# Kernel tuning notes

Measured on AMD Instinct MI355X. Metric: run time of the kernel, lower is better.

Reference implementation:

```python
"""One post-norm DeepNorm layer of a chunk-causal streaming encoder with two parallel token mixers.

Sublayer 1 (token mixing): one combined input projection of x (B,S,D) yields q/k/v for
8 stick-breaking heads, q/k/v for 8 chunked relative-bias attention heads and two D-wide
per-channel gate logits. Each branch is projected back to D, the branches are merged by
sigmoid gates, then one output projection.  x1 = LayerNorm(alpha*x + mix(x)).
Sublayer 2 (channel mixing): squared-ReLU MLP.  x2 = LayerNorm(alpha*x1 + mlp(x1)).

Inputs: x (BATCH, SEQ, D_MODEL) float32 plus parameters. Output: (BATCH, SEQ, D_MODEL).
"""
import jax, jax.numpy as jnp
from jax import lax
import numpy as np

D_MODEL = 1024
BATCH = 8
SEQ = 4096
DEPTH = 1

CHUNK = 64
SB_HEADS = 8
SB_HEAD_DIM = D_MODEL // 16
SB_WIDTH = SB_HEADS * SB_HEAD_DIM
CA_HEADS = 8
CA_HEAD_DIM = D_MODEL // 16
CA_WIDTH = CA_HEADS * CA_HEAD_DIM
CA_PREV_CHUNKS = 8
CA_BAND = (CA_PREV_CHUNKS + 1) * CHUNK
REL_CLIP = 256
Q_BLOCK = 128
D_FF = 4 * D_MODEL
DEEPNORM_ALPHA = (2.0 * DEPTH) ** 0.25
DEEPNORM_BETA = (8.0 * DEPTH) ** -0.25
LN_EPS = 1e-5
IN_COLS = 3 * SB_WIDTH + 3 * CA_WIDTH + 2 * D_MODEL


def _layer_norm(x, g, b):
    xf = x.astype(jnp.float32)
    mu = jnp.mean(xf, axis=-1, keepdims=True)
    var = jnp.mean(jnp.square(xf - mu), axis=-1, keepdims=True)
    y = (xf - mu) * lax.rsqrt(var + LN_EPS) * g.astype(jnp.float32) + b.astype(jnp.float32)
    return y.astype(x.dtype)


def _stick_breaking(q, k, v):
    """q,k,v: (B,S,H,dh). A[t,s] = beta_ts * prod_{s<j<t} (1-beta_tj), s<t strictly."""
    b, s_len, h, dh = q.shape
    scale = dh ** -0.5
    qh = q.transpose(0, 2, 1, 3)
    kh = k.transpose(0, 2, 1, 3)
    vh = v.transpose(0, 2, 1, 3).astype(jnp.float32)
    outs = []
    for i in range(s_len // Q_BLOCK):
        start = i * Q_BLOCK
        end = start + Q_BLOCK
        z = jnp.einsum('bhqd,bhkd->bhqk', qh[:, :, start:end], kh[:, :, :end],
                       preferred_element_type=jnp.float32) * scale
        t_pos = start + jnp.arange(Q_BLOCK)[:, None]
        s_pos = jnp.arange(end)[None, :]
        strict = s_pos < t_pos
        log_keep = jnp.where(strict, jax.nn.log_sigmoid(-z), 0.0)
        between = lax.cumsum(log_keep, axis=3, reverse=True) - log_keep
        a = jnp.where(strict, jnp.exp(jax.nn.log_sigmoid(z) + between), 0.0)
        outs.append(jnp.einsum('bhqk,bhkd->bqhd', a, vh[:, :, :end]))
    o = jnp.concatenate(outs, axis=1)
    return o.reshape(b, s_len, h * dh).astype(q.dtype)


def _rel_index():
    """(CHUNK, CA_BAND) index into the clipped relative-bias table; same for every chunk."""
    i = np.arange(CHUNK)[:, None]
    kk = np.arange(CA_BAND)[None, :]
    dist = (CA_PREV_CHUNKS - kk // CHUNK) * CHUNK + i - kk % CHUNK
    return np.clip(dist, -REL_CLIP, REL_CLIP) + REL_CLIP


def _chunk_attention(q, k, v, rel_bias):
    """q,k,v: (B,S,H,dh). Each frame attends to its own chunk and the previous 8 chunks."""
    b, s_len, h, dh = q.shape
    n_chunks = s_len // CHUNK
    scale = dh ** -0.5
    pad = ((0, 0), (CA_PREV_CHUNKS, 0), (0, 0), (0, 0), (0, 0))
    qc = q.reshape(b, n_chunks, CHUNK, h, dh)
    kc = jnp.pad(k.reshape(b, n_chunks, CHUNK, h, dh), pad)
    vc = jnp.pad(v.reshape(b, n_chunks, CHUNK, h, dh), pad)
    band = jnp.arange(n_chunks)[:, None] + jnp.arange(CA_PREV_CHUNKS + 1)[None, :]
    kb = kc[:, band].reshape(b, n_chunks, CA_BAND, h, dh)
    vb = vc[:, band].reshape(b, n_chunks, CA_BAND, h, dh).astype(jnp.float32)
    scores = jnp.einsum('bcqhd,bckhd->bhcqk', qc, kb,
                        preferred_element_type=jnp.float32) * scale
    bias = rel_bias.astype(jnp.float32)[:, _rel_index()]
    valid = jnp.repeat(band >= CA_PREV_CHUNKS, CHUNK, axis=1)
    scores = jnp.where(valid[None, None, :, None, :], scores + bias[:, None], -jnp.inf)
    p = jax.nn.softmax(scores, axis=-1)
    o = jnp.einsum('bhcqk,bckhd->bcqhd', p, vb)
    return o.reshape(b, s_len, h * dh).astype(q.dtype)


def setup_inputs(seed: int = 0) -> dict:
    key = jax.random.key(seed)
    ks = jax.random.split(key, 13)
    beta = DEEPNORM_BETA
    x = jax.random.normal(ks[0], (BATCH, SEQ, D_MODEL), jnp.float32)
    col_scale = jnp.concatenate([
        jnp.ones((2 * SB_WIDTH,), jnp.float32), jnp.full((SB_WIDTH,), beta, jnp.float32),
        jnp.ones((2 * CA_WIDTH,), jnp.float32), jnp.full((CA_WIDTH,), beta, jnp.float32),
        jnp.ones((2 * D_MODEL,), jnp.float32)])
    w_in = jax.random.normal(ks[1], (D_MODEL, IN_COLS), jnp.float32) * D_MODEL ** -0.5 * col_scale
    b_gate = 0.1 * jax.random.normal(ks[2], (2 * D_MODEL,), jnp.float32)
    w_sb_proj = jax.random.normal(ks[3], (SB_WIDTH, D_MODEL), jnp.float32) * SB_WIDTH ** -0.5 * beta
    w_ca_proj = jax.random.normal(ks[4], (CA_WIDTH, D_MODEL), jnp.float32) * CA_WIDTH ** -0.5 * beta
    rel_bias = 0.2 * jax.random.normal(ks[5], (CA_HEADS, 2 * REL_CLIP + 1), jnp.float32)
    w_out = jax.random.normal(ks[6], (D_MODEL, D_MODEL), jnp.float32) * D_MODEL ** -0.5 * beta
    ln1_g = 1.0 + 0.02 * jax.random.normal(ks[7], (D_MODEL,), jnp.float32)
    ln1_b = 0.02 * jax.random.normal(ks[8], (D_MODEL,), jnp.float32)
    w_mlp_in = jax.random.normal(ks[9], (D_MODEL, D_FF), jnp.float32) * D_MODEL ** -0.5 * beta
    w_mlp_out = jax.random.normal(ks[10], (D_FF, D_MODEL), jnp.float32) * D_FF ** -0.5 * beta
    ln2_g = 1.0 + 0.02 * jax.random.normal(ks[11], (D_MODEL,), jnp.float32)
    ln2_b = 0.02 * jax.random.normal(ks[12], (D_MODEL,), jnp.float32)
    return {"x": x, "w_in": w_in, "b_gate": b_gate, "w_sb_proj": w_sb_proj,
            "w_ca_proj": w_ca_proj, "rel_bias": rel_bias, "w_out": w_out,
            "ln1_g": ln1_g, "ln1_b": ln1_b, "w_mlp_in": w_mlp_in, "w_mlp_out": w_mlp_out,
            "ln2_g": ln2_g, "ln2_b": ln2_b}


def reference(x, w_in, b_gate, w_sb_proj, w_ca_proj, rel_bias, w_out,
              ln1_g, ln1_b, w_mlp_in, w_mlp_out, ln2_g, ln2_b):
    b, s_len, _ = x.shape
    for _layer in range(DEPTH):
        h = x @ w_in
        o = 0
        q_sb = h[..., o:o + SB_WIDTH]; o += SB_WIDTH
        k_sb = h[..., o:o + SB_WIDTH]; o += SB_WIDTH
        v_sb = h[..., o:o + SB_WIDTH]; o += SB_WIDTH
        q_ca = h[..., o:o + CA_WIDTH]; o += CA_WIDTH
        k_ca = h[..., o:o + CA_WIDTH]; o += CA_WIDTH
        v_ca = h[..., o:o + CA_WIDTH]; o += CA_WIDTH
        gate_logits = h[..., o:o + 2 * D_MODEL] + b_gate
        sb_shape = (b, s_len, SB_HEADS, SB_HEAD_DIM)
        ca_shape = (b, s_len, CA_HEADS, CA_HEAD_DIM)
        y_sb = _stick_breaking(q_sb.reshape(sb_shape), k_sb.reshape(sb_shape),
                               v_sb.reshape(sb_shape)) @ w_sb_proj
        y_ca = _chunk_attention(q_ca.reshape(ca_shape), k_ca.reshape(ca_shape),
                                v_ca.reshape(ca_shape), rel_bias) @ w_ca_proj
        gates = jax.nn.sigmoid(gate_logits.astype(jnp.float32))
        merged = (gates[..., :D_MODEL] * y_sb + gates[..., D_MODEL:] * y_ca).astype(x.dtype)
        x = _layer_norm(DEEPNORM_ALPHA * x + merged @ w_out, ln1_g, ln1_b)
        ff = jnp.square(jax.nn.relu(x @ w_mlp_in)) @ w_mlp_out
        x = _layer_norm(DEEPNORM_ALPHA * x + ff, ln2_g, ln2_b)
    return x
```

## Files before the change

### kernel.hip

```cpp
#include <hip/hip_runtime.h>
#include <hip/hip_cooperative_groups.h>
#include <cstdio>
#include <cstdint>
namespace cg = cooperative_groups;
constexpr int MTOK = 32768, DMODEL = 1024, SEQL = 4096, NBATCH = 8, NHEADS = 8, WIDTH = 512, DFF = 4096, NINC = 5120;
namespace pg8 {
#define PG8_LAS __attribute__((address_space(3)))
typedef unsigned short bf16_t;
typedef short bf16x8 __attribute__((ext_vector_type(8)));
typedef float f32x4 __attribute__((ext_vector_type(4)));
typedef unsigned u32x4 __attribute__((ext_vector_type(4)));
constexpr int BM = 256, BK = 64, HALF = 128, HTB = HALF * BK * 2  , STAGE_BYTES = 8 * HTB, NXCD = 8, WGM = 8;

__host__ __device__ __forceinline__ int lds_byte(int r, int c) { const int st = (r >> 4) * 2 + (c >> 5), rr = r & 15, cc = c & 31, ob = rr * 64 + cc * 2; return st * 1024 + (ob ^ (((ob >> 9) & 1) << 5)); }
__host__ __device__ __forceinline__ void stage_rc(int b, int& R, int& C) { const int st = b / 1024, sb = b % 1024, swz = sb ^ (((sb >> 9) & 1) << 5); R = (st >> 1) * 16 + swz / 64; C = (st & 1) * 32 + (swz % 64) / 2; }
__host__ __device__ __forceinline__ int perm32(int rho) { const int n = rho >> 4, i = rho & 15; return 8 * (i >> 2) + 4 * n + (i & 3); }

struct Unit { int pm, pn; };
struct Gemm { const bf16_t* A; const bf16_t* Bt; int M, N, K; };

struct StaticOrder {
    int nM, nN, nwg, G, c;
    __host__ __device__ void init(int M, int N, int G_, int c_) { nM = M / BM; nN = N / BM; nwg = nM * nN; G = G_; c = c_; }
    __host__ __device__ bool next(int i, Unit& u) const {
        const long L = (long)i * G + c; if (L >= nwg) return false;
        int wgid = (int)L; { const int q = nwg / NXCD, r = nwg % NXCD, xcd = wgid % NXCD, off = wgid / NXCD; wgid = (xcd < r ? xcd * (q + 1) : r * (q + 1) + (xcd - r) * q) + off; }
        const int nig = WGM * nN, gid = wgid / nig, fm = gid * WGM, gsz = (nM - fm) < WGM ? (nM - fm) : WGM;
        u.pm = fm + ((wgid % nig) % gsz); u.pn = (wgid % nig) / gsz; return true;
    }
    __device__ __forceinline__ void a_ready(const Unit&) const {}
    __device__ __forceinline__ void done(const Unit&) const {}
};
typedef float f32x2 __attribute__((ext_vector_type(2)));
typedef __bf16 bf16x2_t __attribute__((ext_vector_type(2)));
__device__ __forceinline__ unsigned cvt_pk_bf16(float lo, float hi) { f32x2 v = {lo, hi}; bf16x2_t b = __builtin_convertvector(v, bf16x2_t); return __builtin_bit_cast(unsigned, b); }
__device__ __forceinline__ float sigmoid_f(float v) { return __builtin_amdgcn_rcpf(1.0f + __expf(-v)); }

struct MergeOrder {
    StaticOrder so;
    __host__ __device__ bool next(int i, Unit& u) const { Unit b; if (!so.next(i >> 1, b)) return false; if (i & 1) { u.pm = b.pm + 128; u.pn = b.pn + 4; } else { u = b; } return true; }
    __device__ __forceinline__ void a_ready(const Unit&) const {}
    __device__ __forceinline__ void done(const Unit&) const {}
};

struct EpiIn {
    static constexpr bool PERM = true, AFTER_DRAIN = false;
    bf16_t* qkv;
    bf16_t* gates;
    const float* bgate;
    __device__ __forceinline__ void operator()(const f32x4 (&acc)[2][2][4][2], const Unit& u, int wr, int wc, int fr, int fq) const {
        const int pn = u.pn; const int row0 = u.pm * BM + wr * 64 + fr;
        if (pn < 12) {
            const int t = pn >> 1; bf16_t* base = qkv + (size_t)t * ((size_t)MTOK * 512);
            const int colt = (pn & 1) * 256 + wc * 32 + 8 * fq;
            if (t == 2 || t == 5) {
#pragma unroll
                for (int ai = 0; ai < 2; ++ai)
#pragma unroll
                    for (int m = 0; m < 4; ++m) { const int row = row0 + ai * HALF + m * 16; const int b = row >> 12, s = row & 4095;
                        bf16_t* p = base + ((size_t)(b * 512 + colt) * 4096 + s);
#pragma unroll
                        for (int bj = 0; bj < 2; ++bj)
#pragma unroll
                            for (int n = 0; n < 2; ++n) { const f32x4 v = acc[ai][bj][m][n]; const unsigned w0 = cvt_pk_bf16(v[0], v[1]), w1 = cvt_pk_bf16(v[2], v[3]);
                                bf16_t* pp = p + (size_t)(bj * HALF + 4 * n) * 4096;
                                pp[0] = (bf16_t)(w0 & 0xffffu); pp[4096] = (bf16_t)(w0 >> 16); pp[2 * 4096] = (bf16_t)(w1 & 0xffffu); pp[3 * 4096] = (bf16_t)(w1 >> 16); } }
            } else {
                const float sc = (t == 0 || t == 3) ? 0.125f : 1.0f;
#pragma unroll
                for (int ai = 0; ai < 2; ++ai)
#pragma unroll
                    for (int m = 0; m < 4; ++m) { bf16_t* rowp = base + (size_t)(row0 + ai * HALF + m * 16) * 512 + colt;
#pragma unroll
                        for (int bj = 0; bj < 2; ++bj) { const f32x4 v0 = acc[ai][bj][m][0] * sc, v1 = acc[ai][bj][m][1] * sc;
                            u32x4 w; w.x = cvt_pk_bf16(v0[0], v0[1]); w.y = cvt_pk_bf16(v0[2], v0[3]); w.z = cvt_pk_bf16(v1[0], v1[1]); w.w = cvt_pk_bf16(v1[2], v1[3]);
                            *(u32x4*)(rowp + bj * HALF) = w; } }
            }
        } else {
            const int gc0 = (pn - 12) * 256 + wc * 32 + 8 * fq;
            f32x4 bv[2][2];
#pragma unroll
            for (int bj = 0; bj < 2; ++bj)
#pragma unroll
                for (int n = 0; n < 2; ++n) bv[bj][n] = *(const f32x4*)(bgate + gc0 + bj * HALF + 4 * n);
#pragma unroll
            for (int ai = 0; ai < 2; ++ai)
#pragma unroll
                for (int m = 0; m < 4; ++m) { bf16_t* rowp = gates + (size_t)(row0 + ai * HALF + m * 16) * 2048 + gc0;
#pragma unroll
                    for (int bj = 0; bj < 2; ++bj) { const f32x4 v0 = acc[ai][bj][m][0] + bv[bj][0], v1 = acc[ai][bj][m][1] + bv[bj][1];
                        u32x4 w; w.x = cvt_pk_bf16(sigmoid_f(v0[0]), sigmoid_f(v0[1])); w.y = cvt_pk_bf16(sigmoid_f(v0[2]), sigmoid_f(v0[3]));
                        w.z = cvt_pk_bf16(sigmoid_f(v1[0]), sigmoid_f(v1[1])); w.w = cvt_pk_bf16(sigmoid_f(v1[2]), sigmoid_f(v1[3]));
                        *(u32x4*)(rowp + bj * HALF) = w; } }
        }
    }
};

struct EpiMerge {
    static constexpr bool PERM = true, AFTER_DRAIN = false;
    const bf16_t* gates; float* T; bf16_t* merged;
    __device__ __forceinline__ void operator()(const f32x4 (&acc)[2][2][4][2], const Unit& u, int wr, int wc, int fr, int fq) const {
        const bool ca = u.pm >= 128; const int pm = u.pm & 127, pn = u.pn & 3;
        const int row0 = pm * BM + wr * 64 + fr, col0 = pn * BM + wc * 32 + 8 * fq;
        const bf16_t* gb = gates + (ca ? 1024 : 0) + col0;
#pragma unroll
        for (int ai = 0; ai < 2; ++ai)
#pragma unroll
            for (int m = 0; m < 4; ++m) { const size_t row = (size_t)(row0 + ai * HALF + m * 16);
#pragma unroll
                for (int bj = 0; bj < 2; ++bj) {
                    const u32x4 gw = *(const u32x4*)(gb + row * 2048 + bj * HALF);
                    f32x4 g0, g1;
                    g0[0] = __uint_as_float(gw.x << 16); g0[1] = __uint_as_float(gw.x & 0xffff0000u); g0[2] = __uint_as_float(gw.y << 16); g0[3] = __uint_as_float(gw.y & 0xffff0000u);
                    g1[0] = __uint_as_float(gw.z << 16); g1[1] = __uint_as_float(gw.z & 0xffff0000u); g1[2] = __uint_as_float(gw.w << 16); g1[3] = __uint_as_float(gw.w & 0xffff0000u);
                    f32x4 v0 = acc[ai][bj][m][0] * g0, v1 = acc[ai][bj][m][1] * g1;
                    float* tp = T + row * 1024 + col0 + bj * HALF;
                    if (!ca) { *(f32x4*)tp = v0; *(f32x4*)(tp + 4) = v1; }
                    else { v0 += *(const f32x4*)tp; v1 += *(const f32x4*)(tp + 4);
                        u32x4 w; w.x = cvt_pk_bf16(v0[0], v0[1]); w.y = cvt_pk_bf16(v0[2], v0[3]); w.z = cvt_pk_bf16(v1[0], v1[1]); w.w = cvt_pk_bf16(v1[2], v1[3]);
                        *(u32x4*)(merged + row * 1024 + col0 + bj * HALF) = w; } } }
    }
};

struct EpiRes {
    static constexpr bool PERM = false, AFTER_DRAIN = false;
    const float* base; float* out; float alpha;
    __device__ __forceinline__ void operator()(const f32x4 (&acc)[2][2][4][2], const Unit& u, int wr, int wc, int fr, int fq) const {
        const int row0 = u.pm * BM + wr * 64 + fr, col0 = u.pn * BM + wc * 32 + 4 * fq;
#pragma unroll
        for (int ai = 0; ai < 2; ++ai)
#pragma unroll
            for (int m = 0; m < 4; ++m) { const size_t off = (size_t)(row0 + ai * HALF + m * 16) * 1024 + col0;
#pragma unroll
                for (int bj = 0; bj < 2; ++bj)
#pragma unroll
                    for (int n = 0; n < 2; ++n) { const f32x4 bs = *(const f32x4*)(base + off + bj * HALF + n * 16); *(f32x4*)(out + off + bj * HALF + n * 16) = bs * alpha + acc[ai][bj][m][n]; } }
    }
};

struct EpiRelu2 {
    static constexpr bool PERM = true, AFTER_DRAIN = false;
    bf16_t* O;
    __device__ __forceinline__ void operator()(const f32x4 (&acc)[2][2][4][2], const Unit& u, int wr, int wc, int fr, int fq) const {
        const int row0 = u.pm * BM + wr * 64 + fr, col0 = u.pn * BM + wc * 32 + 8 * fq;
#pragma unroll
        for (int ai = 0; ai < 2; ++ai)
#pragma unroll
            for (int m = 0; m < 4; ++m) { bf16_t* rowp = O + (size_t)(row0 + ai * HALF + m * 16) * DFF + col0;
#pragma unroll
                for (int bj = 0; bj < 2; ++bj) { f32x4 v0 = acc[ai][bj][m][0], v1 = acc[ai][bj][m][1];
#pragma unroll
                    for (int j = 0; j < 4; ++j) { const float a = fmaxf(v0[j], 0.f), b = fmaxf(v1[j], 0.f); v0[j] = a * a; v1[j] = b * b; }
                    u32x4 w; w.x = cvt_pk_bf16(v0[0], v0[1]); w.y = cvt_pk_bf16(v0[2], v0[3]); w.z = cvt_pk_bf16(v1[0], v1[1]); w.w = cvt_pk_bf16(v1[2], v1[3]);
                    *(u32x4*)(rowp + bj * HALF) = w; } }
    }
};

template <class Epi, class Sched, bool ALIGN_EPI = false, bool SP2 = false>
__device__ __forceinline__ void gemm_phase(PG8_LAS unsigned char* lds, const Gemm g, const Sched& S, const Epi& E) {
    const int tid = threadIdx.x, wid = __builtin_amdgcn_readfirstlane(tid >> 6), lane = tid & 63, wr = wid >> 2, wc = wid & 3, fr = lane & 15, fq = lane >> 4;
    const int K = g.K, nt = K / BK;
    unsigned voffA[2], voffB[2];
#pragma unroll
    for (int i = 0; i < 2; ++i) { int R, C; stage_rc(tid * 16 + i * 8192, R, C); const int Rb = Epi::PERM ? ((R & ~31) + perm32(R & 31)) : R;
        voffA[i] = (unsigned)(R * K + C) * 2u; voffB[i] = (unsigned)(Rb * K + C) * 2u; }
    const size_t kstep = (size_t)(BK * 2);
    const size_t hstep = (size_t)HALF * K * 2;
    const size_t tstep = 2 * hstep;
    const unsigned ldsw = (unsigned)wid * 1024u;
    const int aoff = lds_byte(wr * 64 + fr, fq * 8), boff = lds_byte(wc * 32 + fr, fq * 8);
#define PG8_SA(b, h) (((b) * 2 + (h)) * HTB)
#define PG8_SB(b, h) ((4 + (b) * 2 + (h)) * HTB)
#define PG8_STAGE(bufoff, gbase, voff) do { _Pragma("unroll") for (int _i = 0; _i < 2; ++_i) \
        __builtin_amdgcn_global_load_lds((const unsigned*)((const char*)(gbase) + (voff)[_i]), (PG8_LAS unsigned*)(lds + (bufoff) + ldsw + _i * 8192), 16, 0, 0); } while (0)
#define PG8_LDA(dst, b, h) do { _Pragma("unroll") for (int m = 0; m < 4; ++m) _Pragma("unroll") for (int k = 0; k < 2; ++k) dst[m][k] = *(const PG8_LAS bf16x8*)(lds + PG8_SA(b, h) + aoff + m * 2048 + k * 1024); } while (0)
#define PG8_LDB(dst, b, h) do { _Pragma("unroll") for (int n = 0; n < 2; ++n) _Pragma("unroll") for (int k = 0; k < 2; ++k) dst[n][k] = *(const PG8_LAS bf16x8*)(lds + PG8_SB(b, h) + boff + n * 2048 + k * 1024); } while (0)
#define PG8_MMA(ai, bj, At, Bt) do { __builtin_amdgcn_s_setprio(1); _Pragma("unroll") for (int m = 0; m < 4; ++m) _Pragma("unroll") for (int n = 0; n < 2; ++n) _Pragma("unroll") for (int k = 0; k < 2; ++k) \
        acc[ai][bj][m][n] = __builtin_amdgcn_mfma_f32_16x16x32_bf16(Bt[n][k], At[m][k], acc[ai][bj][m][n], 0, 0, 0); __builtin_amdgcn_s_setprio(0); } while (0)
#define PG8_WAIT_V(n) asm volatile("s_waitcnt vmcnt(" #n ")" ::: "memory")
#define PG8_WAIT_L(n) asm volatile("s_waitcnt lgkmcnt(" #n ")" ::: "memory")
#define PG8_BAR __builtin_amdgcn_s_barrier()
#define PG8_SCHED __builtin_amdgcn_sched_barrier(0)
    Unit cur, nxt; int ui = 0;
    if (!S.next(0, cur)) return;
    f32x4 acc[2][2][4][2];
#pragma unroll
    for (int a = 0; a < 2; ++a)
#pragma unroll
        for (int b = 0; b < 2; ++b)
#pragma unroll
            for (int m = 0; m < 4; ++m)
#pragma unroll
                for (int n = 0; n < 2; ++n) acc[a][b][m][n] = (f32x4){0.f, 0.f, 0.f, 0.f};
    bf16x8 At[4][2], B0[2][2], B1[2][2];
    const char* cA = (const char*)g.A + (size_t)cur.pm * tstep; const char* cB = (const char*)g.Bt + (size_t)cur.pn * tstep;
    S.a_ready(cur);
    if constexpr (SP2) {
        PG8_STAGE(PG8_SB(0, 0), cB, voffB); PG8_STAGE(PG8_SB(0, 1), cB + hstep, voffB); PG8_STAGE(PG8_SA(0, 0), cA, voffA); PG8_STAGE(PG8_SA(0, 1), cA + hstep, voffA);
        if (wr == 1) PG8_BAR;
        PG8_WAIT_V(2); PG8_BAR;
        PG8_STAGE(PG8_SB(1, 0), cB + kstep, voffB); PG8_STAGE(PG8_SA(1, 0), cA + kstep, voffA); PG8_STAGE(PG8_SB(1, 1), cB + hstep + kstep, voffB);
        PG8_WAIT_V(6); PG8_BAR;
    } else {
        PG8_STAGE(PG8_SB(0, 0), cB, voffB); PG8_STAGE(PG8_SA(0, 0), cA, voffA); PG8_STAGE(PG8_SB(0, 1), cB + hstep, voffB); PG8_STAGE(PG8_SA(0, 1), cA + hstep, voffA);
        if (wr == 1) PG8_BAR;
        PG8_WAIT_V(4); PG8_BAR;
        PG8_STAGE(PG8_SB(1, 0), cB + kstep, voffB); PG8_STAGE(PG8_SA(1, 0), cA + kstep, voffA); PG8_STAGE(PG8_SB(1, 1), cB + hstep + kstep, voffB);
        PG8_WAIT_V(6); PG8_BAR;
    }
    for (;;) {
        const bool has_next = S.next(ui + 1, nxt);
        const char* nA = has_next ? (const char*)g.A + (size_t)nxt.pm * tstep : cA; const char* nB = has_next ? (const char*)g.Bt + (size_t)nxt.pn * tstep : cB;
        for (int t = 0; t < nt; t += 2) {
            const bool last = (t == nt - 2);
            const char* a1 = cA + (size_t)(t + 1) * kstep;
            const char* a2 = last ? nA : cA + (size_t)(t + 2) * kstep; const char* b2 = last ? nB : cB + (size_t)(t + 2) * kstep;
            const char* a3 = a2 + kstep; const char* b3 = b2 + kstep;
            if (last && has_next) S.a_ready(nxt);
            if constexpr (SP2) {
            PG8_LDB(B0, 0, 0); PG8_LDB(B1, 0, 1); PG8_SCHED; PG8_LDA(At, 0, 0); PG8_STAGE(PG8_SA(1, 1), a1 + hstep, voffA);
            PG8_WAIT_V(8); PG8_WAIT_L(0); PG8_BAR; PG8_MMA(0, 0, At, B0); PG8_MMA(0, 1, At, B1); PG8_BAR; PG8_SCHED;
            PG8_LDA(At, 0, 1); PG8_STAGE(PG8_SB(0, 0), b2, voffB); PG8_STAGE(PG8_SB(0, 1), b2 + hstep, voffB); PG8_STAGE(PG8_SA(0, 0), a2, voffA);
            PG8_WAIT_V(8); PG8_WAIT_L(0); PG8_BAR; PG8_MMA(1, 0, At, B0); PG8_MMA(1, 1, At, B1); PG8_BAR; PG8_SCHED;
            PG8_LDB(B0, 1, 0); PG8_LDB(B1, 1, 1); PG8_SCHED; PG8_LDA(At, 1, 0); PG8_STAGE(PG8_SA(0, 1), a2 + hstep, voffA);
            PG8_WAIT_V(8); PG8_WAIT_L(0); PG8_BAR; PG8_MMA(0, 0, At, B0); PG8_MMA(0, 1, At, B1); PG8_BAR; PG8_SCHED;
            PG8_LDA(At, 1, 1); PG8_STAGE(PG8_SB(1, 0), b3, voffB); PG8_STAGE(PG8_SB(1, 1), b3 + hstep, voffB); PG8_STAGE(PG8_SA(1, 0), a3, voffA);
            PG8_WAIT_V(8); PG8_WAIT_L(0); PG8_BAR; PG8_MMA(1, 0, At, B0); PG8_MMA(1, 1, At, B1); PG8_BAR; PG8_SCHED;
            } else {
            PG8_LDB(B0, 0, 0); PG8_SCHED; PG8_LDA(At, 0, 0); PG8_STAGE(PG8_SA(1, 1), a1 + hstep, voffA);
            PG8_WAIT_L(8); PG8_BAR; PG8_WAIT_L(0); PG8_MMA(0, 0, At, B0); PG8_BAR; PG8_SCHED;
            PG8_LDB(B1, 0, 1); PG8_STAGE(PG8_SB(0, 0), b2, voffB);
            PG8_BAR; PG8_WAIT_L(0); PG8_MMA(0, 1, At, B1); PG8_BAR;
            PG8_LDA(At, 0, 1); PG8_STAGE(PG8_SA(0, 0), a2, voffA);
            PG8_BAR; PG8_WAIT_L(0); PG8_MMA(1, 0, At, B0); PG8_BAR; PG8_SCHED;
            PG8_STAGE(PG8_SB(0, 1), b2 + hstep, voffB);
            PG8_WAIT_V(6); PG8_BAR; PG8_MMA(1, 1, At, B1); PG8_BAR;
            PG8_LDB(B0, 1, 0); PG8_SCHED; PG8_LDA(At, 1, 0); PG8_STAGE(PG8_SA(0, 1), a2 + hstep, voffA);
            PG8_WAIT_L(8); PG8_BAR; PG8_WAIT_L(0); PG8_MMA(0, 0, At, B0); PG8_BAR; PG8_SCHED;
            PG8_LDB(B1, 1, 1); PG8_STAGE(PG8_SB(1, 0), b3, voffB);
            PG8_BAR; PG8_WAIT_L(0); PG8_MMA(0, 1, At, B1); PG8_BAR;
            PG8_LDA(At, 1, 1); PG8_STAGE(PG8_SA(1, 0), a3, voffA);
            PG8_BAR; PG8_WAIT_L(0); PG8_MMA(1, 0, At, B0); PG8_BAR; PG8_SCHED;
            PG8_STAGE(PG8_SB(1, 1), b3 + hstep, voffB);
            PG8_WAIT_V(6); PG8_BAR; PG8_MMA(1, 1, At, B1); PG8_BAR;
            }
        }
        if constexpr (ALIGN_EPI) { if (wr == 0) PG8_BAR; }
        if constexpr (!Epi::AFTER_DRAIN) { E(acc, cur, wr, wc, fr, fq); S.done(cur); }
        if (!has_next) break;
#pragma unroll
        for (int a = 0; a < 2; ++a)
#pragma unroll
            for (int b = 0; b < 2; ++b)
#pragma unroll
                for (int m = 0; m < 4; ++m)
#pragma unroll
                    for (int n = 0; n < 2; ++n) acc[a][b][m][n] = (f32x4){0.f, 0.f, 0.f, 0.f};
        cur = nxt; cA = nA; cB = nB; ++ui;
        if constexpr (ALIGN_EPI) { if (wr == 1) PG8_BAR; }
    }
    PG8_WAIT_V(0);
    if constexpr (!ALIGN_EPI) { if (wr == 0) PG8_BAR; }
    PG8_BAR;
    if constexpr (Epi::AFTER_DRAIN) { E.fused(acc, cur, wr, wc, fr, fq, lds, wid, lane); S.done(cur); }
#undef PG8_SA
#undef PG8_SB
#undef PG8_STAGE
#undef PG8_LDA
#undef PG8_LDB
#undef PG8_MMA
#undef PG8_WAIT_V
#undef PG8_WAIT_L
#undef PG8_BAR
#undef PG8_SCHED
}
}

#define GAS __attribute__((address_space(1)))
#define LAS __attribute__((address_space(3)))
typedef unsigned short bf16;
typedef unsigned v4u __attribute__((ext_vector_type(4)));
typedef unsigned v2u __attribute__((ext_vector_type(2)));
typedef float f32x4 __attribute__((ext_vector_type(4)));
typedef float f32x16 __attribute__((ext_vector_type(16)));
typedef short bf16x8 __attribute__((ext_vector_type(8)));
typedef short s16x4 __attribute__((ext_vector_type(4)));
constexpr int NWAVES = 8;
constexpr float LN_EPS = 1e-5f;
constexpr float DN_ALPHA = 1.189207115002721f;
constexpr int LDS_BYTES = 147456;
#define LDS_WAIT() asm volatile("s_waitcnt lgkmcnt(0)" ::: "memory")

constexpr size_t MiB = 1u << 20;
constexpr size_t WS_W_IN = 2 * MiB, WS_W_SC = 12 * MiB, WS_W_OUT = 14 * MiB, WS_W_MI = 16 * MiB, WS_W_MO = 24 * MiB;
constexpr size_t WS_XB = 32 * MiB;
constexpr size_t WS_QKV = 96 * MiB;
constexpr size_t WS_GATES = 288 * MiB;
constexpr size_t WS_O2 = 416 * MiB;
constexpr size_t WS_T = 96 * MiB;
constexpr size_t WS_MERGED = 224 * MiB;
constexpr size_t WS_H = 96 * MiB;
constexpr size_t WS_END = 480 * MiB;
constexpr size_t WS_CTL = 0, CTL_ZERO_BYTES = 16384;
constexpr int BAR_LDS_OFF = 131072 + 512;

__device__ __forceinline__ float wave_sum(float v) {
#pragma unroll
    for (int o = 1; o < 64; o <<= 1) v += __shfl_xor(v, o);
    return v;
}
__device__ __forceinline__ unsigned pk2(float lo, float hi) { return pg8::cvt_pk_bf16(lo, hi); }

__device__ __forceinline__ void p0_transpose_item(const float* W, int K, int N, bf16* WT, int row_off, LAS float* scr, int item, int lane) {
    const int nblk = N / 32, kb = item / nblk, nb = item % nblk, k0 = 64 * kb, n0 = 32 * nb;
#pragma unroll 8
    for (int i = 0; i < 32; ++i) { const int kk = 2 * i + (lane >> 5); scr[kk * 33 + (lane & 31)] = W[(size_t)(k0 + kk) * N + n0 + (lane & 31)]; }
    LDS_WAIT(); asm volatile("" ::: "memory");
    const int c = lane & 7;
#pragma unroll
    for (int j = 0; j < 4; ++j) { const int n = (lane >> 3) + 8 * j; const LAS float* s = scr + (8 * c) * 33 + n;
        v4u o; o.x = pk2(s[0 * 33], s[1 * 33]); o.y = pk2(s[2 * 33], s[3 * 33]); o.z = pk2(s[4 * 33], s[5 * 33]); o.w = pk2(s[6 * 33], s[7 * 33]);
        *(GAS v4u*)(WT + (size_t)(row_off + n0 + n) * K + k0 + 8 * c) = o; }
    LDS_WAIT(); asm volatile("" ::: "memory");
}

__device__ __forceinline__ void row_to_bf16(const float* xrow, bf16* orow, int lane) {
    const f32x4* xr = (const f32x4*)xrow + lane; v2u* o8 = (v2u*)orow + lane;
#pragma unroll
    for (int j = 0; j < 4; ++j) { const f32x4 v = xr[64 * j]; v2u w; w.x = pk2(v[0], v[1]); w.y = pk2(v[2], v[3]); o8[64 * j] = w; }
}
__device__ __forceinline__ void ln_row(float* row, bf16* brow, const float* g, const float* bta, int lane) {
    f32x4* xr = (f32x4*)row + lane; f32x4 v[4]; float s = 0.f;
#pragma unroll
    for (int j = 0; j < 4; ++j) { v[j] = xr[64 * j]; s += (v[j][0] + v[j][1]) + (v[j][2] + v[j][3]); }
    const float mean = wave_sum(s) * (1.f / 1024.f); float s2 = 0.f;
#pragma unroll
    for (int j = 0; j < 4; ++j) { v[j] = v[j] - mean; s2 += (v[j][0] * v[j][0] + v[j][1] * v[j][1]) + (v[j][2] * v[j][2] + v[j][3] * v[j][3]); }
    const float rstd = 1.f / sqrtf(wave_sum(s2) * (1.f / 1024.f) + LN_EPS);
#pragma unroll
    for (int j = 0; j < 4; ++j) { const f32x4 gg = ((const f32x4*)g)[lane + 64 * j], bb = ((const f32x4*)bta)[lane + 64 * j]; const f32x4 y = v[j] * rstd * gg + bb; xr[64 * j] = y;
        if (brow) { v2u w; w.x = pk2(y[0], y[1]); w.y = pk2(y[2], y[3]); ((v2u*)brow)[lane + 64 * j] = w; } }
}

#define XB_TMO      128
#define XB_XCNT(j)  (256  + 64 * (j))
#define XB_XSUB(j)  (1280 + 64 * (j))
#define XB_XGEN(j)  (2304 + 64 * (j))
#define XB_TOP      3328
#define XB_TOPGEN   3392
#define XCD_BAR_WORDS 3456
#define XB_SPIN_CAP (1u << 18)

__device__ __forceinline__ unsigned xb_ld(unsigned* p)              { return __hip_atomic_load(p, __ATOMIC_RELAXED, __HIP_MEMORY_SCOPE_AGENT); }
__device__ __forceinline__ unsigned xb_add(unsigned* p, unsigned v) { return __hip_atomic_fetch_add(p, v, __ATOMIC_RELAXED, __HIP_MEMORY_SCOPE_AGENT); }
__device__ __forceinline__ unsigned xb_xcc_id() { return (unsigned)__builtin_amdgcn_s_getreg((3 << 11) | 20) & 0xFu; }
#define XB_SPIN(cond, bar) do { unsigned _sp = 0; while (cond) { __builtin_amdgcn_s_sleep(1); \
    if ((++_sp & 255u) == 0u) { if (xb_ld(&(bar)[XB_TMO])) break; if (_sp > XB_SPIN_CAP) { atomicAdd(&(bar)[XB_TMO], 1u); break; } } } } while (0)

struct XcdBarrier {
    unsigned* bar; unsigned x;
    volatile LAS unsigned* st;
};

__device__ __forceinline__ XcdBarrier xcd_barrier_post(unsigned* bar, volatile LAS unsigned* st) {
    XcdBarrier b; b.bar = bar; b.x = xb_xcc_id(); b.st = st;
    if (threadIdx.x == 0) (void)xb_add(&bar[XB_XCNT(b.x)], 1u);
    return b;
}
__device__ __forceinline__ void xcd_barrier_complete(unsigned* bar, unsigned x, unsigned& nloc, unsigned& nx) {
    const unsigned G = gridDim.x * gridDim.y * gridDim.z;
    unsigned sum, cnt, mine, sp = 0u;
    for (;;) {
        sum = 0u; cnt = 0u; mine = 0u;
#pragma unroll
        for (unsigned j = 0; j < 16; ++j) { const unsigned c = xb_ld(&bar[XB_XCNT(j)]); sum += c; cnt += (c > 0u) ? 1u : 0u; mine = (j == x) ? c : mine; }
        if (sum == G) break;
        __builtin_amdgcn_s_sleep(1);
        if ((++sp & 255u) == 0u) { if (xb_ld(&bar[XB_TMO])) break; if (sp > XB_SPIN_CAP) { atomicAdd(&bar[XB_TMO], 1u); break; } }
    }
    nloc = mine > 0u ? mine : 1u; nx = cnt > 0u ? cnt : 1u;
}

__device__ __forceinline__ void xcd_barrier(const XcdBarrier& b) {
    asm volatile("s_waitcnt vmcnt(0)" ::: "memory");
    __syncthreads();
    if (threadIdx.x == 0) {
        unsigned* bar = b.bar;
        __builtin_amdgcn_s_waitcnt(0);
        unsigned nloc = b.st[0], nx = b.st[1];
        if (nloc == 0u) { xcd_barrier_complete(bar, b.x, nloc, nx); b.st[0] = nloc; b.st[1] = nx; }
        const unsigned old = xb_add(&bar[XB_XSUB(b.x)], 1u);
        const unsigned gen = old / nloc;
        if (old + 1u == (gen + 1u) * nloc) {
            __builtin_amdgcn_fence(__ATOMIC_RELEASE, "agent");
            asm volatile("s_waitcnt vmcnt(0)" ::: "memory");
            const unsigned og = xb_add(&bar[XB_TOP], 1u);
            const unsigned tg = og / nx;
            if (og + 1u == (tg + 1u) * nx) xb_add(&bar[XB_TOPGEN], 1u);
            else XB_SPIN(xb_ld(&bar[XB_TOPGEN]) == tg, bar);
            __builtin_amdgcn_fence(__ATOMIC_ACQUIRE, "agent");
            xb_add(&bar[XB_XGEN(b.x)], 1u);
            asm volatile("s_waitcnt vmcnt(0)" ::: "memory");
        } else {
            XB_SPIN(xb_ld(&bar[XB_XGEN(b.x)]) == gen, bar);
            __builtin_amdgcn_fence(__ATOMIC_ACQUIRE, "agent");
            asm volatile("s_waitcnt vmcnt(0)" ::: "memory");
        }
    }
    __syncthreads();
}

#define MFMA32(a, b, c) __builtin_amdgcn_mfma_f32_32x32x16_bf16((a), (b), (c), 0, 0, 0)
__device__ __forceinline__ int crow(int reg, int h) { return (reg & 3) + 8 * (reg >> 2) + 4 * h; }
__device__ __forceinline__ void load_frag4(bf16x8 (&f)[4], const bf16* p, int r, int hi) {
    const bf16x8* q = (const bf16x8*)(p + (size_t)r * 512 + 8 * hi);
#pragma unroll
    for (int s = 0; s < 4; ++s) f[s] = q[2 * s];
}
__device__ __forceinline__ void load_vt(bf16x8 (&v)[2][2], const bf16* p, int r, int hi) {
#pragma unroll
    for (int db = 0; db < 2; ++db)
#pragma unroll
        for (int s = 0; s < 2; ++s) { const s16x4* q = (const s16x4*)(p + (size_t)(db * 32 + r) * 4096 + 16 * s + 4 * hi); const s16x4 lo = q[0], hh = q[2];
            v[db][s] = __builtin_shufflevector(lo, hh, 0, 1, 2, 3, 4, 5, 6, 7); }
}
__device__ __forceinline__ bf16x8 pack8(const float (&p)[16], int s) {
    v4u w; w.x = pk2(p[8 * s], p[8 * s + 1]); w.y = pk2(p[8 * s + 2], p[8 * s + 3]); w.z = pk2(p[8 * s + 4], p[8 * s + 5]); w.w = pk2(p[8 * s + 6], p[8 * s + 7]);
    return __builtin_bit_cast(bf16x8, w);
}
__device__ __forceinline__ void store_o(bf16* orow  , const f32x16& o0, const f32x16& o1, float sc, int hi) {
#pragma unroll
    for (int g = 0; g < 4; ++g) { v2u w0, w1;
        w0.x = pk2(o0[4 * g] * sc, o0[4 * g + 1] * sc); w0.y = pk2(o0[4 * g + 2] * sc, o0[4 * g + 3] * sc);
        w1.x = pk2(o1[4 * g] * sc, o1[4 * g + 1] * sc); w1.y = pk2(o1[4 * g + 2] * sc, o1[4 * g + 3] * sc);
        *(v2u*)(orow + 8 * g + 4 * hi) = w0; *(v2u*)(orow + 32 + 8 * g + 4 * hi) = w1; }
}

__device__ __forceinline__ void sb_unit(const bf16* Q, const bf16* K, const bf16* VT, bf16* O, int bh, int qb, int lane) {
    const int r = lane & 31, hi = lane >> 5, b = bh >> 3, h = bh & 7;
    const size_t rowbase = (size_t)b * SEQL;
    const bf16* Kh = K + rowbase * 512 + h * 64;
    const bf16* VTh = VT + (size_t)bh * 64 * 4096;
    bf16x8 qf[4], kf[4];
    load_frag4(qf, Q + (rowbase + qb * 32) * 512 + h * 64, r, hi);
    load_frag4(kf, Kh + (size_t)(qb * 32) * 512, r, hi);
    f32x16 o0, o1;
#pragma unroll
    for (int i = 0; i < 16; ++i) { o0[i] = 0.f; o1[i] = 0.f; }
    float R = 0.f;
    for (int kb = qb; kb >= 0; --kb) {
        bf16x8 vf[2][2], kn[4];
        load_vt(vf, VTh + kb * 32, r, hi);
        load_frag4(kn, Kh + (size_t)((kb > 0 ? kb - 1 : 0) * 32) * 512, r, hi);
        f32x16 z;
#pragma unroll
        for (int i = 0; i < 16; ++i) z[i] = 0.f;
#pragma unroll
        for (int s = 0; s < 4; ++s) z = MFMA32(kf[s], qf[s], z);
        const bool diag = (kb == qb);
        float lk[16], ls[16], G[4];
#pragma unroll
        for (int g = 0; g < 4; ++g) G[g] = 0.f;
#pragma unroll
        for (int i = 0; i < 16; ++i) {
            const float zi = z[i];
            const bool valid = !diag || (crow(i, hi) < r);
            const float sp = fmaxf(zi, 0.f) + __logf(1.0f + __expf(-fabsf(zi)));
            lk[i] = valid ? -sp : 0.f;
            ls[i] = valid ? (zi - sp) : -INFINITY;
            G[i >> 2] += lk[i];
        }
        float Hh[4], A[4];
#pragma unroll
        for (int g = 0; g < 4; ++g) Hh[g] = __shfl_xor(G[g], 32);
        float run = 0.f;
#pragma unroll
        for (int g = 3; g >= 0; --g) { A[g] = run + (hi ? 0.f : Hh[g]); run += G[g] + Hh[g]; }
        float p[16];
#pragma unroll
        for (int g = 0; g < 4; ++g) { float e = R + A[g];
#pragma unroll
            for (int j = 3; j >= 0; --j) { p[4 * g + j] = __expf(ls[4 * g + j] + e); e += lk[4 * g + j]; } }
        R += run;
        const bf16x8 p0 = pack8(p, 0), p1 = pack8(p, 1);
        o0 = MFMA32(vf[0][0], p0, o0); o0 = MFMA32(vf[0][1], p1, o0);
        o1 = MFMA32(vf[1][0], p0, o1); o1 = MFMA32(vf[1][1], p1, o1);
#pragma unroll
        for (int s = 0; s < 4; ++s) kf[s] = kn[s];
        if (__all(R < -106.0f)) break;
    }
    store_o(O + (rowbase + qb * 32 + r) * 512 + h * 64, o0, o1, 1.0f, hi);
}

__device__ __forceinline__ void ca_unit(const bf16* Q, const bf16* K, const bf16* VT, bf16* O, const LAS float* tab, int bh, int c, int hf, int lane) {
    const int r = lane & 31, hi = lane >> 5, b = bh >> 3, h = bh & 7;
    const size_t rowbase = (size_t)b * SEQL;
    const bf16* Kh = K + rowbase * 512 + h * 64;
    const bf16* VTh = VT + (size_t)bh * 64 * 4096;
    const int t0 = c * 64 + hf * 32;
    const int kb0 = (c > 8 ? c - 8 : 0) * 2, kb1 = (c + 1) * 2;
    bf16x8 qf[4], kf[4];
    load_frag4(qf, Q + (rowbase + t0) * 512 + h * 64, r, hi);
    load_frag4(kf, Kh + (size_t)(kb0 * 32) * 512, r, hi);
    f32x16 o0, o1;
#pragma unroll
    for (int i = 0; i < 16; ++i) { o0[i] = 0.f; o1[i] = 0.f; }
    float mrun = -INFINITY, l = 0.f;
    const float bias_far = tab[512];
    for (int kb = kb0; kb < kb1; ++kb) {
        bf16x8 vf[2][2], kn[4];
        load_vt(vf, VTh + kb * 32, r, hi);
        load_frag4(kn, Kh + (size_t)((kb + 1 < kb1 ? kb + 1 : kb) * 32) * 512, r, hi);
        f32x16 z;
#pragma unroll
        for (int i = 0; i < 16; ++i) z[i] = 0.f;
#pragma unroll
        for (int s = 0; s < 4; ++s) z = MFMA32(kf[s], qf[s], z);
        const int k0 = kb * 32;
        float zz[16];
        if (t0 - (k0 + 31) >= 256) {
#pragma unroll
            for (int i = 0; i < 16; ++i) zz[i] = z[i] + bias_far;
        } else {
            const int d0 = t0 + r - k0 + 256;
#pragma unroll
            for (int i = 0; i < 16; ++i) { int idx = d0 - crow(i, hi); idx = idx < 0 ? 0 : (idx > 512 ? 512 : idx); zz[i] = z[i] + tab[idx]; }
        }
        float mx = zz[0];
#pragma unroll
        for (int i = 1; i < 16; ++i) mx = fmaxf(mx, zz[i]);
        mx = fmaxf(mx, __shfl_xor(mx, 32));
        const float mnew = fmaxf(mrun, mx);
        const float alpha = __expf(mrun - mnew);
        float p[16]; float ps = 0.f;
#pragma unroll
        for (int i = 0; i < 16; ++i) { p[i] = __expf(zz[i] - mnew); ps += p[i]; }
        l = l * alpha + ps; mrun = mnew;
#pragma unroll
        for (int i = 0; i < 16; ++i) { o0[i] *= alpha; o1[i] *= alpha; }
        const bf16x8 p0 = pack8(p, 0), p1 = pack8(p, 1);
        o0 = MFMA32(vf[0][0], p0, o0); o0 = MFMA32(vf[0][1], p1, o0);
        o1 = MFMA32(vf[1][0], p0, o1); o1 = MFMA32(vf[1][1], p1, o1);
#pragma unroll
        for (int s = 0; s < 4; ++s) kf[s] = kn[s];
    }
    l += __shfl_xor(l, 32);
    store_o(O + (rowbase + t0 + r) * 512 + h * 64, o0, o1, 1.0f / l, hi);
}

struct Args { const float* x; const float* w_in; const float* b_gate; const float* w_sb; const float* w_ca; const float* rel_bias; const float* w_out; const float* ln1_g; const float* ln1_b;
              const float* w_mi; const float* w_mo; const float* ln2_g; const float* ln2_b; float* out; unsigned char* ws; };

__global__ void __launch_bounds__(NWAVES * 64, 2) mk_fwd(Args a) {
    extern __shared__ __attribute__((aligned(16))) unsigned char lds_raw[];
    LAS unsigned char* lds = (LAS unsigned char*)lds_raw;
    cg::grid_group grid = cg::this_grid();
    const int tid = threadIdx.x, lane = tid & 63, wave = __builtin_amdgcn_readfirstlane(tid >> 6);
    const int G = gridDim.x, bx = blockIdx.x;
    const int vcu = (G % 8 == 0) ? (bx % 8) * (G / 8) + bx / 8 : bx;
    const int gw = vcu * NWAVES + wave, NGW = G * NWAVES;
    unsigned char* ws = a.ws;
    bf16* W_IN = (bf16*)(ws + WS_W_IN); bf16* W_SC = (bf16*)(ws + WS_W_SC); bf16* W_OUT = (bf16*)(ws + WS_W_OUT); bf16* W_MI = (bf16*)(ws + WS_W_MI); bf16* W_MO = (bf16*)(ws + WS_W_MO);
    bf16* XB = (bf16*)(ws + WS_XB); bf16* QKV = (bf16*)(ws + WS_QKV); bf16* GATES = (bf16*)(ws + WS_GATES); bf16* O2 = (bf16*)(ws + WS_O2);
    float* T = (float*)(ws + WS_T); bf16* MERGED = (bf16*)(ws + WS_MERGED); bf16* HB = (bf16*)(ws + WS_H);
    constexpr size_t QSZ = (size_t)MTOK * 512;
    volatile LAS unsigned* bst = (volatile LAS unsigned*)(lds + BAR_LDS_OFF);
    if (tid < 4) bst[tid] = 0u;
    __syncthreads();
    const XcdBarrier bar = xcd_barrier_post((unsigned*)(ws + WS_CTL), bst);

    {
        LAS float* scr = (LAS float*)(lds + wave * 16384);
        constexpr int I_IN = (DMODEL / 64) * (NINC / 32), I_SB = (WIDTH / 64) * (DMODEL / 32), I_OUT = (DMODEL / 64) * (DMODEL / 32), I_MI = (DMODEL / 64) * (DFF / 32), I_MO = (DFF / 64) * (DMODEL / 32);
        constexpr int NITEMS = I_IN + 2 * I_SB + I_OUT + I_MI + I_MO;
        for (int it = gw; it < NITEMS; it += NGW) {
            int q = it;
            if (q < I_IN) { p0_transpose_item(a.w_in, DMODEL, NINC, W_IN, 0, scr, q, lane); continue; } q -= I_IN;
            if (q < I_SB) { p0_transpose_item(a.w_sb, WIDTH, DMODEL, W_SC, 0, scr, q, lane); continue; } q -= I_SB;
            if (q < I_SB) { p0_transpose_item(a.w_ca, WIDTH, DMODEL, W_SC, DMODEL, scr, q, lane); continue; } q -= I_SB;
            if (q < I_OUT) { p0_transpose_item(a.w_out, DMODEL, DMODEL, W_OUT, 0, scr, q, lane); continue; } q -= I_OUT;
            if (q < I_MI) { p0_transpose_item(a.w_mi, DMODEL, DFF, W_MI, 0, scr, q, lane); continue; } q -= I_MI;
            p0_transpose_item(a.w_mo, DFF, DMODEL, W_MO, 0, scr, q, lane);
        }
        for (int m = gw; m < MTOK; m += NGW) row_to_bf16(a.x + (size_t)m * DMODEL, XB + (size_t)m * DMODEL, lane);
    }
    grid.sync();

    {
        pg8::Gemm g{XB, W_IN, MTOK, NINC, DMODEL}; pg8::StaticOrder S; S.init(MTOK, NINC, G, bx);
        pg8::EpiIn E{QKV, GATES, a.b_gate};
        pg8::gemm_phase<pg8::EpiIn, pg8::StaticOrder, true, true>(lds, g, S, E);
    }
    xcd_barrier(bar);

    {
        LAS float* tab = (LAS float*)lds;
        for (int i = tid; i < NHEADS * 513; i += NWAVES * 64) tab[i] = a.rel_bias[i];
        __syncthreads();
        for (int u = gw; u < 16384; u += NGW) {
            if (u < 8192) { const int bh = u >> 7, qb = u & 127; sb_unit(QKV, QKV + QSZ, QKV + 2 * QSZ, O2, bh, qb, lane); }
            else { const int v = u - 8192, bh = v >> 7, c = (v & 127) >> 1, hf = v & 1; ca_unit(QKV + 3 * QSZ, QKV + 4 * QSZ, QKV + 5 * QSZ, O2 + QSZ, tab + (bh & 7) * 513, bh, c, hf, lane); }
        }
        __syncthreads();
    }
    xcd_barrier(bar);

    {
        pg8::Gemm g{O2, W_SC, 2 * MTOK, 2 * DMODEL, WIDTH}; pg8::MergeOrder S; S.so.init(MTOK, DMODEL, G, bx);
        pg8::EpiMerge E{GATES, T, MERGED};
        pg8::gemm_phase<pg8::EpiMerge, pg8::MergeOrder, true, true>(lds, g, S, E);
    }
    xcd_barrier(bar);

    {
        pg8::Gemm g{MERGED, W_OUT, MTOK, DMODEL, DMODEL}; pg8::StaticOrder S; S.init(MTOK, DMODEL, G, bx);
        pg8::EpiRes E{a.x, a.out, DN_ALPHA};
        pg8::gemm_phase<pg8::EpiRes, pg8::StaticOrder, true, true>(lds, g, S, E);
    }
    xcd_barrier(bar);

    for (int m = gw; m < MTOK; m += NGW) ln_row(a.out + (size_t)m * DMODEL, XB + (size_t)m * DMODEL, a.ln1_g, a.ln1_b, lane);
    xcd_barrier(bar);

    {
        pg8::Gemm g{XB, W_MI, MTOK, DFF, DMODEL}; pg8::StaticOrder S; S.init(MTOK, DFF, G, bx);
        pg8::EpiRelu2 E{HB};
        pg8::gemm_phase<pg8::EpiRelu2, pg8::StaticOrder, true, true>(lds, g, S, E);
    }
    xcd_barrier(bar);

    {
        pg8::Gemm g{HB, W_MO, MTOK, DMODEL, DFF}; pg8::StaticOrder S; S.init(MTOK, DMODEL, G, bx);
        pg8::EpiRes E{a.out, a.out, DN_ALPHA};
        pg8::gemm_phase<pg8::EpiRes, pg8::StaticOrder, true, true>(lds, g, S, E);
    }
    xcd_barrier(bar);

    for (int m = gw; m < MTOK; m += NGW) ln_row(a.out + (size_t)m * DMODEL, nullptr, a.ln2_g, a.ln2_b, lane);
}

extern "C" void kernel_launch(void* const* d_in, const int* in_sizes, int n_in, void* d_out, int out_size, void* d_ws, size_t ws_size, hipStream_t stream) {
    static int grid = 0;
    if (grid == 0) {
        if (n_in != 13 || in_sizes[0] != MTOK * DMODEL || out_size != MTOK * DMODEL || ws_size < WS_END) { fprintf(stderr, "kernel_launch: unexpected shapes (n_in %d, in0 %d, out %d, ws %zu); nothing launched\n", n_in, n_in > 0 ? in_sizes[0] : -1, out_size, ws_size); grid = -1; return; }
        int dev = 0, cus = 0, per_cu = 0;
        if (hipGetDevice(&dev) != hipSuccess || hipDeviceGetAttribute(&cus, hipDeviceAttributeMultiprocessorCount, dev) != hipSuccess) { fprintf(stderr, "kernel_launch: device query failed\n"); grid = -1; return; }
        if (hipFuncSetAttribute((const void*)mk_fwd, hipFuncAttributeMaxDynamicSharedMemorySize, LDS_BYTES) != hipSuccess) { fprintf(stderr, "kernel_launch: hipFuncSetAttribute failed\n"); grid = -1; return; }
        if (hipOccupancyMaxActiveBlocksPerMultiprocessor(&per_cu, (const void*)mk_fwd, NWAVES * 64, LDS_BYTES) != hipSuccess || per_cu < 1) { fprintf(stderr, "kernel_launch: occupancy query says %d blocks per CU\n", per_cu); per_cu = 1; }
        (void)hipGetLastError();
        grid = cus * 1;
    }
    if (grid < 0) return;
    if (hipMemsetAsync((char*)d_ws + WS_CTL, 0, CTL_ZERO_BYTES, stream) != hipSuccess) { fprintf(stderr, "kernel_launch: memset failed\n"); return; }
    Args a{};
    a.x = (const float*)d_in[0]; a.w_in = (const float*)d_in[1]; a.b_gate = (const float*)d_in[2]; a.w_sb = (const float*)d_in[3]; a.w_ca = (const float*)d_in[4]; a.rel_bias = (const float*)d_in[5];
    a.w_out = (const float*)d_in[6]; a.ln1_g = (const float*)d_in[7]; a.ln1_b = (const float*)d_in[8]; a.w_mi = (const float*)d_in[9]; a.w_mo = (const float*)d_in[10]; a.ln2_g = (const float*)d_in[11]; a.ln2_b = (const float*)d_in[12];
    a.out = (float*)d_out; a.ws = (unsigned char*)d_ws;
    void* args[] = {&a};
    const hipError_t e = hipLaunchCooperativeKernel((const void*)mk_fwd, dim3(grid), dim3(NWAVES * 64), args, LDS_BYTES, stream);
    if (e != hipSuccess) fprintf(stderr, "kernel_launch: cooperative launch failed: %s (grid %d)\n", hipGetErrorString(e), grid);
}
```

Measured before the change: 1.570 ms.

## Store Q/K/V in MFMA-fragment-tiled layout so attention loads are contiguous

The input-projection epilogue now writes Q, K and the transposed V into a per-(batch,head) tiled layout laid out in the exact order that each lane's MFMA operand fragment is read. The attention units then load each fragment as one contiguous 16-byte vector per lane with 1 KB strides, instead of strided row loads and two 8-byte V loads shuffled together. This targets memory-coalescing cost in the stick-breaking and chunk attention inner loops. The price is more scattered 2-byte stores for V in the GEMM epilogue and tight coupling between producer and consumer layouts.

```diff
diff --git a/kernel.hip b/kernel.hip
--- a/kernel.hip
+++ b/kernel.hip
@@ -57,24 +57,25 @@
 #pragma unroll
                 for (int ai = 0; ai < 2; ++ai)
 #pragma unroll
-                    for (int m = 0; m < 4; ++m) { const int row = row0 + ai * HALF + m * 16; const int b = row >> 12, s = row & 4095;
-                        bf16_t* p = base + ((size_t)(b * 512 + colt) * 4096 + s);
-#pragma unroll
-                        for (int bj = 0; bj < 2; ++bj)
+                    for (int m = 0; m < 4; ++m) { const int row = row0 + ai * HALF + m * 16; const int b = row >> 12, tt = row & 4095;
+                        const int kb = tt >> 5, s = (tt >> 4) & 1, k16 = tt & 15, hi = (k16 >> 2) & 1, j = ((k16 >> 3) << 2) | (k16 & 3);
+#pragma unroll
+                        for (int bj = 0; bj < 2; ++bj) { const int col = colt + bj * HALF, h = col >> 6, d0 = col & 63, db = d0 >> 5, r0 = d0 & 31;
+                            bf16_t* pp = base + ((((((size_t)(b * 8 + h) * 128 + kb) * 2 + db) * 2 + s) * 64 + hi * 32 + r0) * 8 + j);
 #pragma unroll
                             for (int n = 0; n < 2; ++n) { const f32x4 v = acc[ai][bj][m][n]; const unsigned w0 = cvt_pk_bf16(v[0], v[1]), w1 = cvt_pk_bf16(v[2], v[3]);
-                                bf16_t* pp = p + (size_t)(bj * HALF + 4 * n) * 4096;
-                                pp[0] = (bf16_t)(w0 & 0xffffu); pp[4096] = (bf16_t)(w0 >> 16); pp[2 * 4096] = (bf16_t)(w1 & 0xffffu); pp[3 * 4096] = (bf16_t)(w1 >> 16); } }
+                                pp[(4 * n) * 8] = (bf16_t)(w0 & 0xffffu); pp[(4 * n + 1) * 8] = (bf16_t)(w0 >> 16); pp[(4 * n + 2) * 8] = (bf16_t)(w1 & 0xffffu); pp[(4 * n + 3) * 8] = (bf16_t)(w1 >> 16); } } }
             } else {
                 const float sc = (t == 0 || t == 3) ? 0.125f : 1.0f;
 #pragma unroll
                 for (int ai = 0; ai < 2; ++ai)
 #pragma unroll
-                    for (int m = 0; m < 4; ++m) { bf16_t* rowp = base + (size_t)(row0 + ai * HALF + m * 16) * 512 + colt;
-#pragma unroll
-                        for (int bj = 0; bj < 2; ++bj) { const f32x4 v0 = acc[ai][bj][m][0] * sc, v1 = acc[ai][bj][m][1] * sc;
+                    for (int m = 0; m < 4; ++m) { const int row = row0 + ai * HALF + m * 16; const int b = row >> 12, tt = row & 4095, blk = tt >> 5, r = tt & 31;
+#pragma unroll
+                        for (int bj = 0; bj < 2; ++bj) { const int col = colt + bj * HALF, h = col >> 6, d0 = col & 63, s = d0 >> 4, hi = (d0 >> 3) & 1;
+                            const f32x4 v0 = acc[ai][bj][m][0] * sc, v1 = acc[ai][bj][m][1] * sc;
                             u32x4 w; w.x = cvt_pk_bf16(v0[0], v0[1]); w.y = cvt_pk_bf16(v0[2], v0[3]); w.z = cvt_pk_bf16(v1[0], v1[1]); w.w = cvt_pk_bf16(v1[2], v1[3]);
-                            *(u32x4*)(rowp + bj * HALF) = w; } }
+                            *(u32x4*)(base + (((((size_t)(b * 8 + h) * 128 + blk) * 4 + s) * 64 + hi * 32 + r) * 8)) = w; } }
             }
         } else {
             const int gc0 = (pn - 12) * 256 + wc * 32 + 8 * fq;
@@ -412,17 +413,17 @@
 
 #define MFMA32(a, b, c) __builtin_amdgcn_mfma_f32_32x32x16_bf16((a), (b), (c), 0, 0, 0)
 __device__ __forceinline__ int crow(int reg, int h) { return (reg & 3) + 8 * (reg >> 2) + 4 * h; }
-__device__ __forceinline__ void load_frag4(bf16x8 (&f)[4], const bf16* p, int r, int hi) {
-    const bf16x8* q = (const bf16x8*)(p + (size_t)r * 512 + 8 * hi);
-#pragma unroll
-    for (int s = 0; s < 4; ++s) f[s] = q[2 * s];
-}
-__device__ __forceinline__ void load_vt(bf16x8 (&v)[2][2], const bf16* p, int r, int hi) {
+__device__ __forceinline__ void load_frag4(bf16x8 (&f)[4], const bf16* p  , int lane) {
+    const bf16x8* q = (const bf16x8*)p + lane;
+#pragma unroll
+    for (int s = 0; s < 4; ++s) f[s] = q[64 * s];
+}
+__device__ __forceinline__ void load_vt(bf16x8 (&v)[2][2], const bf16* p  , int lane) {
+    const bf16x8* q = (const bf16x8*)p + lane;
 #pragma unroll
     for (int db = 0; db < 2; ++db)
 #pragma unroll
-        for (int s = 0; s < 2; ++s) { const s16x4* q = (const s16x4*)(p + (size_t)(db * 32 + r) * 4096 + 16 * s + 4 * hi); const s16x4 lo = q[0], hh = q[2];
-            v[db][s] = __builtin_shufflevector(lo, hh, 0, 1, 2, 3, 4, 5, 6, 7); }
+        for (int s = 0; s < 2; ++s) v[db][s] = q[64 * (db * 2 + s)];
 }
 __device__ __forceinline__ bf16x8 pack8(const float (&p)[16], int s) {
     v4u w; w.x = pk2(p[8 * s], p[8 * s + 1]); w.y = pk2(p[8 * s + 2], p[8 * s + 3]); w.z = pk2(p[8 * s + 4], p[8 * s + 5]); w.w = pk2(p[8 * s + 6], p[8 * s + 7]);
@@ -439,19 +440,19 @@
 __device__ __forceinline__ void sb_unit(const bf16* Q, const bf16* K, const bf16* VT, bf16* O, int bh, int qb, int lane) {
     const int r = lane & 31, hi = lane >> 5, b = bh >> 3, h = bh & 7;
     const size_t rowbase = (size_t)b * SEQL;
-    const bf16* Kh = K + rowbase * 512 + h * 64;
-    const bf16* VTh = VT + (size_t)bh * 64 * 4096;
+    const bf16* Kh = K + (size_t)bh * 128 * 2048;
+    const bf16* VTh = VT + (size_t)bh * 128 * 2048;
     bf16x8 qf[4], kf[4];
-    load_frag4(qf, Q + (rowbase + qb * 32) * 512 + h * 64, r, hi);
-    load_frag4(kf, Kh + (size_t)(qb * 32) * 512, r, hi);
+    load_frag4(qf, Q + ((size_t)bh * 128 + qb) * 2048, lane);
+    load_frag4(kf, Kh + (size_t)qb * 2048, lane);
     f32x16 o0, o1;
 #pragma unroll
     for (int i = 0; i < 16; ++i) { o0[i] = 0.f; o1[i] = 0.f; }
     float R = 0.f;
     for (int kb = qb; kb >= 0; --kb) {
         bf16x8 vf[2][2], kn[4];
-        load_vt(vf, VTh + kb * 32, r, hi);
-        load_frag4(kn, Kh + (size_t)((kb > 0 ? kb - 1 : 0) * 32) * 512, r, hi);
+        load_vt(vf, VTh + (size_t)kb * 2048, lane);
+        load_frag4(kn, Kh + (size_t)(kb > 0 ? kb - 1 : 0) * 2048, lane);
         f32x16 z;
 #pragma unroll
         for (int i = 0; i < 16; ++i) z[i] = 0.f;
@@ -495,13 +496,13 @@
 __device__ __forceinline__ void ca_unit(const bf16* Q, const bf16* K, const bf16* VT, bf16* O, const LAS float* tab, int bh, int c, int hf, int lane) {
     const int r = lane & 31, hi = lane >> 5, b = bh >> 3, h = bh & 7;
     const size_t rowbase = (size_t)b * SEQL;
-    const bf16* Kh = K + rowbase * 512 + h * 64;
-    const bf16* VTh = VT + (size_t)bh * 64 * 4096;
+    const bf16* Kh = K + (size_t)bh * 128 * 2048;
+    const bf16* VTh = VT + (size_t)bh * 128 * 2048;
     const int t0 = c * 64 + hf * 32;
     const int kb0 = (c > 8 ? c - 8 : 0) * 2, kb1 = (c + 1) * 2;
     bf16x8 qf[4], kf[4];
-    load_frag4(qf, Q + (rowbase + t0) * 512 + h * 64, r, hi);
-    load_frag4(kf, Kh + (size_t)(kb0 * 32) * 512, r, hi);
+    load_frag4(qf, Q + ((size_t)bh * 128 + (t0 >> 5)) * 2048, lane);
+    load_frag4(kf, Kh + (size_t)kb0 * 2048, lane);
     f32x16 o0, o1;
 #pragma unroll
     for (int i = 0; i < 16; ++i) { o0[i] = 0.f; o1[i] = 0.f; }
@@ -509,8 +510,8 @@
     const float bias_far = tab[512];
     for (int kb = kb0; kb < kb1; ++kb) {
         bf16x8 vf[2][2], kn[4];
-        load_vt(vf, VTh + kb * 32, r, hi);
-        load_frag4(kn, Kh + (size_t)((kb + 1 < kb1 ? kb + 1 : kb) * 32) * 512, r, hi);
+        load_vt(vf, VTh + (size_t)kb * 2048, lane);
+        load_frag4(kn, Kh + (size_t)(kb + 1 < kb1 ? kb + 1 : kb) * 2048, lane);
         f32x16 z;
 #pragma unroll
         for (int i = 0; i < 16; ++i) z[i] = 0.f;
```

New measurement: 1.399 ms. -10.9%, faster.
